# Optimization experiments

Hardware: AMD Instinct MI355X
Metric: run time of the kernel (lower is better)

## Reference

```python
import math
import jax, jax.numpy as jnp
from jax import lax

D_MODEL = 1024
BATCH = 8
SEQ = 2048
DEPTH = 2
DEC_BATCH = 128
DEC_SEQ = 1
PAST_LEN = 16384

N_EVEN = (DEPTH + 1) // 2
N_ODD = DEPTH // 2
RMS_EPS = 1e-6
NORM_EPS = 1e-5

RET_HEADS = 4
RET_DK = D_MODEL // RET_HEADS // 2
RET_DV = D_MODEL // RET_HEADS
RET_QK_WIDTH = RET_HEADS * RET_DK
RET_V_WIDTH = RET_HEADS * RET_DV
RET_CHUNK = 128
ROPE_BASE = 10000.0

S5_GROUP = 16
S5_WIDTH = D_MODEL
S5_GROUPS = S5_WIDTH // S5_GROUP
S5_STATE = 64
S5_DT_MIN = 1e-3
S5_DT_MAX = 1e-1

HG_HEAD_DIM = 128
HG_WIDTH = D_MODEL
HG_HEADS = HG_WIDTH // HG_HEAD_DIM
HG_CHUNK = 64

MIX0_WIDTH = RET_V_WIDTH + S5_WIDTH
IN0_WIDTH = 2 * RET_QK_WIDTH + 2 * RET_V_WIDTH + 2 * S5_WIDTH
SPLIT0 = (RET_QK_WIDTH, 2 * RET_QK_WIDTH, 2 * RET_QK_WIDTH + RET_V_WIDTH,
          2 * RET_QK_WIDTH + 2 * RET_V_WIDTH, 2 * RET_QK_WIDTH + 2 * RET_V_WIDTH + S5_WIDTH)
IN1_WIDTH = 4 * HG_WIDTH


def rms_norm(x, w):
    x32 = x.astype(jnp.float32)
    y = x32 * lax.rsqrt(jnp.mean(x32 * x32, axis=-1, keepdims=True) + RMS_EPS)
    return y.astype(x.dtype) * w


def head_group_norm(o, w):
    mu = jnp.mean(o, axis=-1, keepdims=True)
    c = o - mu
    y = c * lax.rsqrt(jnp.mean(c * c, axis=-1, keepdims=True) + NORM_EPS)
    return y.reshape(o.shape[0], o.shape[1], -1) * w.astype(jnp.float32)


def head_rms_norm(o, w):
    y = o * lax.rsqrt(jnp.mean(o * o, axis=-1, keepdims=True) + RMS_EPS)
    return y.reshape(o.shape[0], o.shape[1], -1) * w.astype(jnp.float32)


def rotary(x, pos):
    half = x.shape[-1] // 2
    inv = ROPE_BASE ** (-jnp.arange(half, dtype=jnp.float32) / half)
    ang = pos.astype(jnp.float32)[:, None] * inv[None, :]
    cos = jnp.cos(ang)[None, :, None, :]
    sin = jnp.sin(ang)[None, :, None, :]
    x1, x2 = x[..., :half], x[..., half:]
    return jnp.concatenate([x1 * cos - x2 * sin, x1 * sin + x2 * cos], axis=-1)


def retention(q, k, v, s0):
    bsz, t, nh, _ = q.shape
    dv = v.shape[-1]
    blk = math.gcd(t, RET_CHUNK)
    nblk = t // blk
    log_gamma = jnp.log1p(-jnp.exp2(-5.0 - jnp.arange(nh, dtype=jnp.float32)))
    idx = jnp.arange(blk, dtype=jnp.float32)
    diff = idx[:, None] - idx[None, :]
    decay_mask = jnp.where(diff >= 0, jnp.exp(log_gamma[:, None, None] * jnp.maximum(diff, 0.0)), 0.0)
    q_decay = jnp.exp(log_gamma[:, None] * (idx + 1.0))[:, :, None]
    k_decay = jnp.exp(log_gamma[:, None] * (blk - 1.0 - idx))[:, :, None]
    blk_decay = jnp.exp(log_gamma * blk)[:, None, None]

    def to_blocks(a):
        return a.reshape(bsz, nblk, blk, nh, a.shape[-1]).transpose(1, 0, 3, 2, 4)

    def step(s, inp):
        qb, kb, vb = inp
        scores = jnp.einsum('bhld,bhmd->bhlm', qb, kb) * decay_mask
        o = (jnp.einsum('bhlm,bhme->bhle', scores, vb)
             + jnp.einsum('bhld,bhde->bhle', qb * q_decay, s))
        s = blk_decay * s + jnp.einsum('bhld,bhle->bhde', kb * k_decay, vb)
        return s, o

    s, o = lax.scan(step, s0, (to_blocks(q), to_blocks(k), to_blocks(v)))
    o = o.transpose(1, 0, 3, 2, 4).reshape(bsz, t, nh, dv)
    return o, s


def s5_scan(u, lam_re, lam_im, log_dt, b_re, b_im, c_re, c_im, d_skip, s0_re, s0_im):
    bsz, t, w = u.shape
    f32 = jnp.float32
    lam_re = lam_re.astype(f32); lam_im = lam_im.astype(f32)
    b_re = b_re.astype(f32); b_im = b_im.astype(f32)
    c_re = c_re.astype(f32); c_im = c_im.astype(f32)
    ug = u.reshape(bsz, t, S5_GROUPS, S5_GROUP).transpose(1, 0, 2, 3)
    dt = jnp.exp(log_dt.astype(f32))[:, None]
    mag = jnp.exp(lam_re * dt)
    ang = lam_im * dt
    lb_re = mag * jnp.cos(ang)
    lb_im = mag * jnp.sin(ang)
    nr = lb_re - 1.0
    den = lam_re * lam_re + lam_im * lam_im
    fac_re = (nr * lam_re + lb_im * lam_im) / den
    fac_im = (lb_im * lam_re - nr * lam_im) / den
    bb_re = fac_re[..., None] * b_re - fac_im[..., None] * b_im
    bb_im = fac_re[..., None] * b_im + fac_im[..., None] * b_re
    x_re = jnp.einsum('tbgc,gpc->tbgp', ug, bb_re)
    x_im = jnp.einsum('tbgc,gpc->tbgp', ug, bb_im)
    s0_re = s0_re.astype(f32); s0_im = s0_im.astype(f32)
    x_re = x_re.at[0].add(lb_re * s0_re - lb_im * s0_im)
    x_im = x_im.at[0].add(lb_re * s0_im + lb_im * s0_re)
    a_re = jnp.broadcast_to(lb_re, (t, 1, S5_GROUPS, S5_STATE))
    a_im = jnp.broadcast_to(lb_im, (t, 1, S5_GROUPS, S5_STATE))

    def combine(e1, e2):
        a1r, a1i, b1r, b1i = e1
        a2r, a2i, b2r, b2i = e2
        return (a2r * a1r - a2i * a1i, a2r * a1i + a2i * a1r,
                a2r * b1r - a2i * b1i + b2r, a2r * b1i + a2i * b1r + b2i)

    _, _, h_re, h_im = lax.associative_scan(combine, (a_re, a_im, x_re, x_im), axis=0)
    y = jnp.einsum('tbgp,gcp->tbgc', h_re, c_re) - jnp.einsum('tbgp,gcp->tbgc', h_im, c_im)
    y = y.transpose(1, 0, 2, 3).reshape(bsz, t, w) + d_skip.astype(f32) * u
    return y, h_re[-1], h_im[-1]


def hgrn2_chunkwise(q, log_f, k, i, s0):
    bsz, t, nh, dk = q.shape
    blk = math.gcd(t, HG_CHUNK)
    nblk = t // blk
    causal = jnp.tril(jnp.ones((blk, blk), dtype=bool))[:, :, None]

    def to_blocks(a):
        return a.reshape(bsz, nblk, blk, nh, a.shape[-1]).transpose(1, 0, 3, 2, 4)

    def step(s, inp):
        qb, fb, kb, ib = inp
        cum = jnp.cumsum(fb, axis=2)
        rel = cum[:, :, :, None, :] - cum[:, :, None, :, :]
        wdec = jnp.exp(jnp.where(causal, rel, -jnp.inf))
        att = jnp.einsum('bhld,bhlmd,bhmd->bhlm', qb, wdec, kb)
        o = (jnp.einsum('bhlm,bhme->bhle', att, ib)
             + jnp.einsum('bhld,bhde->bhle', qb * jnp.exp(cum), s))
        last = cum[:, :, -1:, :]
        s = (jnp.exp(last[:, :, 0, :])[..., None] * s
             + jnp.einsum('bhld,bhle->bhde', kb * jnp.exp(last - cum), ib))
        return s, o

    s, o = lax.scan(step, s0, (to_blocks(q), to_blocks(log_f), to_blocks(k), to_blocks(i)))
    o = o.transpose(1, 0, 3, 2, 4).reshape(bsz, t, nh, dk)
    return o, s


def hgrn_lower_bound(p, layer):
    sm = jax.nn.softmax(p.astype(jnp.float32), axis=0)
    return (jnp.cumsum(sm, axis=0) - sm[0])[layer]


def even_mixer(h, pos, s_ret, s5_re0, s5_im0, w_in, gn_w, lam_re, lam_im, log_dt,
               b_re, b_im, c_re, c_im, d_skip, glu_w, glu_b, w_out):
    bsz, t, _ = h.shape
    f32 = jnp.float32
    z = h @ w_in
    q, k, v, g_a, u, g_b = jnp.split(z, SPLIT0, axis=-1)
    q = rotary(q.astype(f32).reshape(bsz, t, RET_HEADS, RET_DK), pos)
    k = rotary(k.astype(f32).reshape(bsz, t, RET_HEADS, RET_DK), pos) * (RET_DK ** -0.5)
    v = v.astype(f32).reshape(bsz, t, RET_HEADS, RET_DV)
    o_ret, s_ret_new = retention(q, k, v, s_ret.astype(f32))
    a_out = head_group_norm(o_ret, gn_w).astype(h.dtype) * jax.nn.silu(g_a)
    y5, s5_re_new, s5_im_new = s5_scan(u.astype(f32), lam_re, lam_im, log_dt, b_re, b_im,
                                       c_re, c_im, d_skip, s5_re0, s5_im0)
    y5 = jax.nn.gelu(y5).astype(h.dtype)
    y5 = y5 * jax.nn.sigmoid(y5 @ glu_w + glu_b)
    b_out = y5 * jax.nn.silu(g_b)
    out = jnp.concatenate([a_out, b_out], axis=-1) @ w_out
    return out, s_ret_new, s5_re_new, s5_im_new


def odd_mixer(h, s_hg, lower_bound, w_in, norm_w, w_out):
    bsz, t, _ = h.shape
    f32 = jnp.float32
    z = h @ w_in
    q, f_raw, i, g = jnp.split(z, 4, axis=-1)
    q = jax.nn.silu(q.astype(f32))
    f_gate = lower_bound + (1.0 - lower_bound) * jax.nn.sigmoid(f_raw.astype(f32))
    log_f = jnp.log(f_gate)
    k = 1.0 - f_gate
    shp = (bsz, t, HG_HEADS, HG_HEAD_DIM)
    o, s_new = hgrn2_chunkwise(q.reshape(shp), log_f.reshape(shp), k.reshape(shp),
                               i.astype(f32).reshape(shp), s_hg.astype(f32))
    o = head_rms_norm(o, norm_w).astype(h.dtype) * jax.nn.silu(g)
    return o @ w_out, s_new


def trunk(x, pos, ret_s, s5r_s, s5i_s, hg_s, weights):
    (norm_w, final_norm_w, w_in0, ret_gn_w, s5_lam_re, s5_lam_im, s5_log_dt, s5_b_re, s5_b_im,
     s5_c_re, s5_c_im, s5_d, s5_glu_w, s5_glu_b, w_out0, w_in1, hg_lower_bounds, hg_norm_w, w_out1) = weights
    new_ret, new_s5r, new_s5i, new_hg = [], [], [], []
    for layer in range(DEPTH):
        h = rms_norm(x, norm_w[layer])
        if layer % 2 == 0:
            e = layer // 2
            mix, sr, s5r, s5i = even_mixer(h, pos, ret_s[e], s5r_s[e], s5i_s[e], w_in0[e], ret_gn_w[e],
                                           s5_lam_re[e], s5_lam_im[e], s5_log_dt[e], s5_b_re[e], s5_b_im[e],
                                           s5_c_re[e], s5_c_im[e], s5_d[e], s5_glu_w[e], s5_glu_b[e], w_out0[e])
            new_ret.append(sr.astype(x.dtype))
            new_s5r.append(s5r.astype(x.dtype))
            new_s5i.append(s5i.astype(x.dtype))
        else:
            o_idx = layer // 2
            lb = hgrn_lower_bound(hg_lower_bounds, layer)
            mix, sh = odd_mixer(h, hg_s[o_idx], lb, w_in1[o_idx], hg_norm_w[o_idx], w_out1[o_idx])
            new_hg.append(sh.astype(x.dtype))
        x = x + mix
    y = rms_norm(x, final_norm_w)
    return y, jnp.stack(new_ret), jnp.stack(new_s5r), jnp.stack(new_s5i), jnp.stack(new_hg)


def setup_inputs(seed: int = 0) -> dict:
    key = jax.random.key(seed)
    ks = jax.random.split(key, 32)
    f32 = jnp.float32

    def nrm(k, shape, scale):
        return jax.random.normal(k, shape, f32) * scale

    n_idx = jnp.arange(S5_STATE, dtype=f32)
    return {
# ... rest of the reference not shown
```

## Files before the change

kernel.hip:

```cpp
#include <hip/hip_runtime.h>
#include <hip/hip_cooperative_groups.h>
#include <cstdio>
namespace cg = cooperative_groups;

#ifndef PH_MAX
#define PH_MAX 13
#endif
#ifndef COOP
#define COOP 1
#endif

typedef unsigned short bf16_t;
typedef short bf16x8 __attribute__((ext_vector_type(8)));
typedef float f32x4 __attribute__((ext_vector_type(4)));
typedef unsigned u32x4 __attribute__((ext_vector_type(4)));
typedef unsigned u32x2 __attribute__((ext_vector_type(2)));
#define LAS __attribute__((address_space(3)))
#define DEVI __device__ __forceinline__

constexpr int TT = 2048, NBP = 8, MP = 16384, MS = 128, DM = 1024;
constexpr size_t MiB = (size_t)1 << 20;
constexpr size_t O_YP = 0, O_YS = 16777216, O_RETP = 16908288, O_RETS = 17956864, O_S5RP = 34734080, O_S5IP = 34766848,
                 O_S5RS = 34799616, O_S5IS = 35323904, O_HGP = 35848192, O_HGS = 36896768;
constexpr size_t WS_WIN0T = 0, WS_BT1 = 10 * MiB, WS_KT = 18 * MiB, WS_WGLUT = 34 * MiB, WS_WOUT0T = 36 * MiB, WS_WIN1T = 40 * MiB,
                 WS_BT2 = 48 * MiB, WS_Q = 60 * MiB, WS_KN = 76 * MiB, WS_VT = 92 * MiB, WS_SGA = 124 * MiB, WS_SGB = 156 * MiB,
                 WS_A2 = 188 * MiB, WS_Y5 = 0, WS_X1B = 60 * MiB, WS_SG1 = 0, WS_Q1 = 96 * MiB, WS_CUM = 128 * MiB, WS_IT = 192 * MiB,
                 WS_HKV = 32 * MiB;
constexpr size_t WS_MISC = 240 * MiB;
constexpr size_t WS_WOUT1T = WS_MISC;
constexpr size_t WS_ROPE = WS_MISC + 2 * MiB;
constexpr size_t WS_SSQ1 = WS_ROPE + 1280 * 1024;
constexpr size_t WS_SSQ2 = WS_SSQ1 + MiB;
constexpr size_t WS_H0S = WS_SSQ2 + MiB;
constexpr size_t WS_ZS = WS_H0S + 512 * 1024;
constexpr size_t WS_Y5S = WS_ZS + 2560 * 1024;
constexpr size_t WS_MIX0S = WS_Y5S + 512 * 1024;
constexpr size_t WS_X1S = WS_MIX0S + MiB;
constexpr size_t WS_X1SB = WS_X1S + 512 * 1024;
constexpr size_t WS_Z1S = WS_X1SB + 512 * 1024;
constexpr size_t WS_O1S = WS_Z1S + 2 * MiB;
constexpr size_t WS_BBG = WS_O1S + 512 * 1024;
constexpr size_t WS_LAM1 = WS_BBG + 512 * 1024;
constexpr size_t WS_LAM16 = WS_LAM1 + 32 * 1024;
constexpr size_t WS_LB = WS_LAM16 + 32 * 1024;
constexpr size_t WS_SSQ1S = WS_LB + 4096;
constexpr size_t WS_SSQ2S = WS_SSQ1S + MiB;
constexpr size_t WS_END = WS_SSQ2S + MiB;
static_assert(WS_END <= 256 * MiB, "workspace overflow");

struct Params {
    const float *xp, *xs, *sret, *s5r, *s5i, *shg, *normw, *fnormw, *win0, *gnw, *lamre, *lamim, *logdt, *bre, *bim, *cre, *cim, *s5d,
        *gluw, *glub, *wout0, *win1, *hglb, *hgnw, *wout1;
    float* out;
    char* ws;
    int ph_lo, ph_hi;
};

DEVI bf16_t f2bf(float f) { unsigned u = __float_as_uint(f); u += 0x7FFFu + ((u >> 16) & 1u); return (bf16_t)(u >> 16); }
DEVI float bf2f(bf16_t b) { return __uint_as_float(((unsigned)b) << 16); }
DEVI unsigned pack2(float lo, float hi) { return (unsigned)f2bf(lo) | ((unsigned)f2bf(hi) << 16); }
DEVI float bflo(unsigned w) { return __uint_as_float(w << 16); }
DEVI float bfhi(unsigned w) { return __uint_as_float(w & 0xffff0000u); }
DEVI float sigm(float x) { return 1.f / (1.f + __expf(-x)); }
DEVI float silu_(float x) { return x * sigm(x); }
DEVI float gelu_(float x) { float u = 1.5957691216f * (x + 0.044715f * x * x * x); return x / (1.f + __expf(-u)); }
DEVI u32x2 pack4(f32x4 v) { u32x2 r; r.x = pack2(v[0], v[1]); r.y = pack2(v[2], v[3]); return r; }
DEVI float wave_sum(float v) {
#pragma unroll
    for (int o = 32; o > 0; o >>= 1) v += __shfl_xor(v, o);
    return v;
}
DEVI float grp16_sum(float v) { v += __shfl_xor(v, 1); v += __shfl_xor(v, 2); v += __shfl_xor(v, 4); v += __shfl_xor(v, 8); return v; }
DEVI f32x4 mfma16(bf16x8 a, bf16x8 b, f32x4 c) { return __builtin_amdgcn_mfma_f32_16x16x32_bf16(a, b, c, 0, 0, 0); }
DEVI float row_rstd16(const float* ssq, size_t row) {
    const f32x4 a = *(const f32x4*)(ssq + row * 4), b = *(const f32x4*)(ssq + (MP + row) * 4), c = *(const f32x4*)(ssq + (2 * (size_t)MP + row) * 4), d = *(const f32x4*)(ssq + (3 * (size_t)MP + row) * 4);
    float s = (a[0] + a[1] + a[2] + a[3]) + (b[0] + b[1] + b[2] + b[3]) + (c[0] + c[1] + c[2] + c[3]) + (d[0] + d[1] + d[2] + d[3]);
    return rsqrtf(s * (1.0f / 1024.0f) + 1e-6f);
}

constexpr int BM = 256, BK = 64, HALF = 128, HTB = HALF * BK * 2, NXCD = 8, WGM = 8;
DEVI int lds_byte(int r, int c) { const int st = (r >> 4) * 2 + (c >> 5), rr = r & 15, cc = c & 31, ob = rr * 64 + cc * 2; return st * 1024 + (ob ^ (((ob >> 9) & 1) << 5)); }
DEVI void stage_rc(int b, int& R, int& C) { const int st = b / 1024, sb = b % 1024, swz = sb ^ (((sb >> 9) & 1) << 5); R = (st >> 1) * 16 + swz / 64; C = (st & 1) * 32 + (swz % 64) / 2; }

enum { K_Q = 0, K_K, K_VT, K_GA, K_U, K_GB, K_SIN0, K_E5, K_Y5, K_GLU, K_SGLU, K_OUT0, K_SOUT0, K_Q1, K_F, K_IT, K_G1, K_SIN1, K_OUT1, K_SOUT1 };
enum { L_IN0 = 0, L_IN0S, L_GA, L_GB, L_GLU, L_GLUS, L_OUT0, L_OUT0S, L_IN1, L_IN1S, L_OUT1, L_OUT1S };

struct Unit { const char* a; const char* b; int kind, pm, pn; };

DEVI void static_order(int L, int nM, int nN, int& pm, int& pn) {
    const int nwg = nM * nN; int wgid = L;
    { const int q = nwg / NXCD, r = nwg % NXCD, xcd = wgid % NXCD, off = wgid / NXCD; wgid = (xcd < r ? xcd * (q + 1) : r * (q + 1) + (xcd - r) * q) + off; }
    const int nig = WGM * nN, gid = wgid / nig, fm = gid * WGM, gsz = (nM - fm) < WGM ? (nM - fm) : WGM;
    pm = fm + ((wgid % nig) % gsz); pn = (wgid % nig) / gsz;
}

struct Sched {
    int list, G, c; char* wsp; float* outp;
    DEVI bool next(int i, Unit& u) const {
        const int L = i * G + c; const char* ws = wsp;
        switch (list) {
        case L_IN0: {
            if (L >= 1280) return false; int pm, pn; static_order(L, 64, 20, pm, pn); u.pm = pm; u.pn = pn;
            const char* h0 = (const char*)(outp + O_RETS);
            if (pn >= 4 && pn < 8) { u.kind = K_VT; u.a = ws + WS_WIN0T + (size_t)(1024 + 256 * (pn - 4)) * 2048; u.b = h0 + (size_t)pm * 256 * 2048; }
            else { u.kind = pn < 2 ? K_Q : pn < 4 ? K_K : pn < 12 ? K_GA : pn < 16 ? K_U : K_GB; u.a = h0 + (size_t)pm * 256 * 2048; u.b = ws + WS_WIN0T + (size_t)pn * 256 * 2048; }
            return true; }
        case L_IN0S: if (L >= 20) return false; u.pm = 0; u.pn = L; u.kind = K_SIN0; u.a = ws + WS_H0S; u.b = ws + WS_WIN0T + (size_t)L * 256 * 2048; return true;
        case L_GA: if (L >= 256) return false; u.pm = L & 3; u.pn = L >> 2; u.kind = K_E5; u.a = ws + WS_A2 + ((size_t)(L >> 2) * 1024 + (L & 3) * 256) * 768; u.b = ws + WS_BT1 + (size_t)(L >> 2) * 256 * 512; return true;
        case L_GB: if (L >= 256) return false; u.pm = L & 3; u.pn = L >> 2; u.kind = K_Y5; u.a = ws + WS_A2 + ((size_t)(L >> 2) * 1024 + (L & 3) * 256) * 768; u.b = ws + WS_BT2 + (size_t)(L >> 2) * 256 * 768; return true;
        case L_GLU: { if (L >= 256) return false; int pm, pn; static_order(L, 64, 4, pm, pn); u.pm = pm; u.pn = pn; u.kind = K_GLU; u.a = ws + WS_Y5 + (size_t)pm * 256 * 32; u.b = ws + WS_WGLUT + (size_t)pn * 256 * 2048; return true; }
        case L_GLUS: if (L >= 4) return false; u.pm = 0; u.pn = L; u.kind = K_SGLU; u.a = ws + WS_Y5S; u.b = ws + WS_WGLUT + (size_t)L * 256 * 2048; return true;
        case L_OUT0: { if (L >= 256) return false; int pm, pn; static_order(L, 64, 4, pm, pn); u.pm = pm; u.pn = pn; u.kind = K_OUT0; u.a = (const char*)(outp + O_HGS) + (size_t)pm * 256 * 4096; u.b = ws + WS_WOUT0T + (size_t)pn * 256 * 4096; return true; }
        case L_OUT0S: if (L >= 4) return false; u.pm = 0; u.pn = L; u.kind = K_SOUT0; u.a = ws + WS_MIX0S; u.b = ws + WS_WOUT0T + (size_t)L * 256 * 4096; return true;
        case L_IN1: {
            if (L >= 1024) return false; int pm, pn; static_order(L, 64, 16, pm, pn); u.pm = pm; u.pn = pn;
            if (pn >= 8 && pn < 12) { u.kind = K_IT; u.a = ws + WS_WIN1T + (size_t)(256 * pn) * 2048; u.b = ws + WS_X1B + (size_t)pm * 256 * 2048; }
            else { u.kind = pn < 4 ? K_Q1 : pn < 8 ? K_F : K_G1; u.a = ws + WS_X1B + (size_t)pm * 256 * 2048; u.b = ws + WS_WIN1T + (size_t)pn * 256 * 2048; }
            return true; }
        case L_IN1S: if (L >= 16) return false; u.pm = 0; u.pn = L; u.kind = K_SIN1; u.a = ws + WS_X1SB; u.b = ws + WS_WIN1T + (size_t)L * 256 * 2048; return true;
        case L_OUT1: { if (L >= 256) return false; int pm, pn; static_order(L, 64, 4, pm, pn); u.pm = pm; u.pn = pn; u.kind = K_OUT1; u.a = ws + WS_Q1 + (size_t)pm * 256 * 2048; u.b = ws + WS_WOUT1T + (size_t)pn * 256 * 2048; return true; }
        case L_OUT1S: if (L >= 4) return false; u.pm = 0; u.pn = L; u.kind = K_SOUT1; u.a = ws + WS_O1S; u.b = ws + WS_WOUT1T + (size_t)L * 256 * 2048; return true;
        }
        return false;
    }
};

DEVI void epilogue(const Params& p, const f32x4 (&acc)[2][2][4][2], const Unit& u, int wr, int wc, int fr, int fq) {
    char* ws = p.ws;
    const int kind = u.kind;
    if (kind == K_Q || kind == K_K) {
        const float* rope = (const float*)(ws + WS_ROPE);
// ... 432 lines not shown
        s = wave_sum(s);
        const float r = rsqrtf(s * (1.0f / 1024.0f) + 1e-6f);
#pragma unroll
        for (int i = 0; i < 4; ++i) { const f32x4 w = *(const f32x4*)(p.normw + i * 256 + lane * 4); *(u32x2*)(d + i * 256 + lane * 4) = pack4(v[i] * r * w); }
    }
    for (int i = bid * 512 + tid; i < 128 * 1024 / 8; i += G * 512) {
        const u32x4 z = {0u, 0u, 0u, 0u};
        *(u32x4*)((bf16_t*)(ws + WS_Y5S) + 128 * 1024 + (size_t)i * 8) = z;
        *(u32x4*)((bf16_t*)(ws + WS_X1SB) + 128 * 1024 + (size_t)i * 8) = z;
        *(u32x4*)((bf16_t*)(ws + WS_O1S) + 128 * 1024 + (size_t)i * 8) = z;
        *(u32x4*)((bf16_t*)(ws + WS_MIX0S) + 128 * 2048 + (size_t)i * 16) = z;
        *(u32x4*)((bf16_t*)(ws + WS_MIX0S) + 128 * 2048 + (size_t)i * 16 + 8) = z;
    }
    float* rope = (float*)(ws + WS_ROPE);
    for (int i = bid * 512 + tid; i < 2049 * 64; i += G * 512) {
        const int pr = i >> 6, j = i & 63; const double pos = pr == 2048 ? 16384.0 : (double)pr;
        const double inv = exp2(-(double)j * (13.287712379549449 / 64.0));
        const double rev = pos * inv * 0.15915494309189535; const double fr = rev - floor(rev); const double a = fr * 6.283185307179586;
        rope[pr * 128 + j] = (float)cos(a); rope[pr * 128 + 64 + j] = (float)sin(a);
    }
    float* lb = (float*)(ws + WS_LB);
    for (int i = bid * 512 + tid; i < 1024; i += G * 512) lb[i] = 1.f / (1.f + expf(p.hglb[i] - p.hglb[1024 + i]));
}

DEVI float ret_lg(int h) { return log1pf(-exp2f(-5.0f - (float)h)); }

DEVI void phase_R1(const int TIDX, const int BIDX, bf16_t* L, const Params& p) {
    const int tid = TIDX, wid = tid >> 6, lane = tid & 63, r16 = lane & 15, g = lane >> 4;
    const bf16_t* kt = (const bf16_t*)(p.ws + WS_KT); const bf16_t* vt = (const bf16_t*)(p.ws + WS_VT);
    float* kvt = p.out + O_YP;
    for (int it = BIDX; it < 512; it += gridDim.x) {
        const int bh = it >> 4, c = it & 15, h = bh & 3, t0 = c * 128; const float lg = ret_lg(h);
        __syncthreads();
        { const int d = tid >> 2, seg = tid & 3;
#pragma unroll
          for (int q = 0; q < 4; ++q) {
              const int l0 = seg * 32 + q * 8;
              const u32x4 v = *(const u32x4*)(kt + ((size_t)bh * 128 + d) * 2048 + t0 + l0);
              u32x4 o; const unsigned* vv = (const unsigned*)&v; unsigned* oo = (unsigned*)&o;
#pragma unroll
              for (int j = 0; j < 4; ++j) oo[j] = pack2(bflo(vv[j]) * __expf(lg * (float)(127 - l0 - 2 * j)), bfhi(vv[j]) * __expf(lg * (float)(126 - l0 - 2 * j)));
              *(u32x4*)(L + d * 136 + l0) = o; } }
        __syncthreads();
        bf16x8 bfr[2][4];
#pragma unroll
        for (int ct = 0; ct < 2; ++ct)
#pragma unroll
            for (int kk = 0; kk < 4; ++kk) bfr[ct][kk] = *(const bf16x8*)(vt + ((size_t)bh * 256 + wid * 32 + ct * 16 + r16) * 2048 + t0 + kk * 32 + g * 8);
#pragma unroll
        for (int rt = 0; rt < 8; ++rt) {
            f32x4 a0 = {0.f, 0.f, 0.f, 0.f}, a1 = a0;
#pragma unroll
            for (int kk = 0; kk < 4; ++kk) { const bf16x8 a = *(const bf16x8*)(L + (rt * 16 + r16) * 136 + kk * 32 + g * 8); a0 = mfma16(a, bfr[0][kk], a0); a1 = mfma16(a, bfr[1][kk], a1); }
            float* d0 = kvt + (((size_t)bh * 16 + c) * 256 + wid * 32 + r16) * 128 + rt * 16 + g * 4;
            *(f32x4*)d0 = a0; *(f32x4*)(d0 + 16 * 128) = a1;
        }
    }
}

DEVI void phase_R2(const int TIDX, const int BIDX, const Params& p) {
    float* kvt = p.out + O_YP;
    for (int i = BIDX * 512 + TIDX; i < 32 * 256 * 16; i += gridDim.x * 512) {
        const int q = i & 15, e = (i >> 4) & 255, bh = i >> 12, h = bh & 3; const float dec = __expf(ret_lg(h) * 128.f);
        f32x4 s0 = {0.f, 0.f, 0.f, 0.f}, s1 = s0;
#pragma unroll 4
        for (int c = 0; c < 16; ++c) {
            float* ptr = kvt + (((size_t)bh * 16 + c) * 256 + e) * 128 + q * 8;
            const f32x4 v0 = *(const f32x4*)ptr, v1 = *(const f32x4*)(ptr + 4);
            u32x4 o; o.x = pack2(s0[0], s0[1]); o.y = pack2(s0[2], s0[3]); o.z = pack2(s1[0], s1[1]); o.w = pack2(s1[2], s1[3]);
            *(u32x4*)ptr = o;
            s0 = s0 * dec + v0; s1 = s1 * dec + v1;
        }
        float* o = p.out + O_RETP + ((size_t)bh * 128 + q * 8) * 256 + e;
#pragma unroll
        for (int j = 0; j < 4; ++j) { o[(size_t)j * 256] = s0[j]; o[(size_t)(j + 4) * 256] = s1[j]; }
    }
}

DEVI void phase_R3(const int TIDX, const int BIDX, bf16_t* L, const Params& p) {
    const int tid = TIDX, wid = tid >> 6, lane = tid & 63, r16 = lane & 15, g = lane >> 4;
    const bf16_t* Q = (const bf16_t*)(p.ws + WS_Q); const bf16_t* KN = (const bf16_t*)(p.ws + WS_KN); const bf16_t* vt = (const bf16_t*)(p.ws + WS_VT);
    const bf16_t* sga = (const bf16_t*)(p.ws + WS_SGA); bf16_t* mix = (bf16_t*)(p.out + O_HGS);
    const float* kvt = p.out + O_YP;
    bf16_t* strip = L + wid * 16 * 136;
    for (int it = BIDX; it < 512; it += gridDim.x) {
        const int bh = it >> 4, c = it & 15, h = bh & 3, b = bh >> 2, l0 = wid * 16; const size_t tok0 = (size_t)b * 2048 + c * 128; const float lg = ret_lg(h);
        bf16x8 qa[4];
#pragma unroll
        for (int kk = 0; kk < 4; ++kk) qa[kk] = *(const bf16x8*)(Q + (tok0 + l0 + r16) * 512 + h * 128 + kk * 32 + g * 8);
        __syncthreads();
        for (int j = 0; j < 8; ++j) {
            f32x4 s = {0.f, 0.f, 0.f, 0.f};
            if (j <= wid) {
#pragma unroll
                for (int kk = 0; kk < 4; ++kk) s = mfma16(qa[kk], *(const bf16x8*)(KN + (tok0 + j * 16 + r16) * 512 + h * 128 + kk * 32 + g * 8), s);
            }
#pragma unroll
            for (int r = 0; r < 4; ++r) {
                const int li = l0 + g * 4 + r, mi = j * 16 + r16; const float v = (j <= wid && li >= mi) ? s[r] * __expf(lg * (float)(li - mi)) : 0.f;
                strip[(g * 4 + r) * 136 + mi] = f2bf(v);
            }
        }
        f32x4 acc[16];
#pragma unroll
        for (int jt = 0; jt < 16; ++jt) acc[jt] = (f32x4){0.f, 0.f, 0.f, 0.f};
        if (c > 0) {
            const float* sb = kvt + ((size_t)bh * 16 + c) * 256 * 128;
#pragma unroll
            for (int jt = 0; jt < 16; ++jt)
#pragma unroll
                for (int kk = 0; kk < 4; ++kk) acc[jt] = mfma16(qa[kk], *(const bf16x8*)(sb + (size_t)(jt * 16 + r16) * 128 + kk * 32 + g * 8), acc[jt]);
            float qd[4];
#pragma unroll
            for (int r = 0; r < 4; ++r) qd[r] = __expf(lg * (float)(l0 + g * 4 + r + 1));
#pragma unroll
            for (int jt = 0; jt < 16; ++jt)
#pragma unroll
                for (int r = 0; r < 4; ++r) acc[jt][r] *= qd[r];
        }
        __syncthreads();
        for (int kk = 0; kk <= (wid >> 1); ++kk) {
            const bf16x8 a = *(const bf16x8*)(strip + r16 * 136 + kk * 32 + g * 8);
#pragma unroll
            for (int jt = 0; jt < 16; ++jt) acc[jt] = mfma16(a, *(const bf16x8*)(vt + ((size_t)bh * 256 + jt * 16 + r16) * 2048 + c * 128 + kk * 32 + g * 8), acc[jt]);
        }
        float mu[4], rs[4];
#pragma unroll
        for (int r = 0; r < 4; ++r) {
            float s = 0.f;
#pragma unroll
            for (int jt = 0; jt < 16; ++jt) s += acc[jt][r];
            s = grp16_sum(s); mu[r] = s * (1.f / 256.f);
            float q = 0.f;
#pragma unroll
            for (int jt = 0; jt < 16; ++jt) { const float d = acc[jt][r] - mu[r]; q += d * d; }
            q = grp16_sum(q); rs[r] = rsqrtf(q * (1.f / 256.f) + 1e-5f);
        }
#pragma unroll
        for (int jt = 0; jt < 16; ++jt) {
            const int e = jt * 16 + r16; const float gw = p.gnw[h * 256 + e];
#pragma unroll
            for (int r = 0; r < 4; ++r) {
                const size_t token = tok0 + l0 + g * 4 + r;
                const float v = (acc[jt][r] - mu[r]) * rs[r] * gw * bf2f(sga[token * 1024 + h * 256 + e]);
                mix[token * 2048 + h * 256 + e] = f2bf(v);
            }
        }
    }
}

DEVI void phase_s5scan(const int TIDX, const int BIDX, const Params& p) {
    const int wid = TIDX >> 6, lane = TIDX & 63;
    const float* e5 = p.out + O_HGS; bf16_t* a2 = (bf16_t*)(p.ws + WS_A2); const float* lam16 = (const float*)(p.ws + WS_LAM16);
    for (int it = BIDX * 8 + wid; it < 512; it += gridDim.x * 8) {
        const int b = it >> 6, g = it & 63;
        const float ar = lam16[(g * 64 + lane) * 2], ai = lam16[(g * 64 + lane) * 2 + 1];
        float hr = 0.f, hi = 0.f;
        for (int jb = 0; jb < 128; jb += 16) {
            float er[16], ei[16];
#pragma unroll
            for (int j = 0; j < 16; ++j) { const float* ep = e5 + ((size_t)g * 1024 + b * 128 + jb + j) * 128; er[j] = ep[lane]; ei[j] = ep[64 + lane]; }
#pragma unroll
            for (int j = 0; j < 16; ++j) {
                bf16_t* hp = a2 + ((size_t)g * 1024 + b * 128 + jb + j) * 384 + 256;
                hp[lane] = f2bf(hr); hp[64 + lane] = f2bf(hi);
                const float nr = ar * hr - ai * hi + er[j], ni = ar * hi + ai * hr + ei[j];
                hr = nr; hi = ni;
            }
        }
        p.out[O_S5RP + (size_t)(b * 64 + g) * 64 + lane] = hr; p.out[O_S5IP + (size_t)(b * 64 + g) * 64 + lane] = hi;
    }
}

DEVI void phase_H1(const int TIDX, const int BIDX, bf16_t* L, const Params& p) {
    const int tid = TIDX, wid = tid >> 6, lane = tid & 63, r16 = lane & 15, g = lane >> 4;
    float* cum = (float*)(p.ws + WS_CUM); const bf16_t* itp = (const bf16_t*)(p.ws + WS_IT); float* hkv = (float*)(p.ws + WS_HKV);
    float* tot = (float*)(L + 128 * 136);
    for (int it = BIDX; it < 1024; it += gridDim.x) {
        const int bh = it >> 4, c = it & 15, h = bh & 7, b = bh >> 3; const size_t tok0 = (size_t)b * 2048 + c * 128;
        const int d = tid & 127, part = tid >> 7;
        float* col = cum + (tok0 + part * 32) * 1024 + h * 128 + d;
        float lf[32]; float s = 0.f;
#pragma unroll
        for (int l = 0; l < 32; ++l) { lf[l] = col[(size_t)l * 1024]; s += lf[l]; }
        __syncthreads();
        tot[part * 128 + d] = s;
        __syncthreads();
        float off = 0.f, last = 0.f;
#pragma unroll
        for (int pp = 0; pp < 4; ++pp) { const float t = tot[pp * 128 + d]; if (pp < part) off += t; last += t; }
        float cc = off;
#pragma unroll
        for (int l = 0; l < 32; ++l) {
            cc += lf[l]; col[(size_t)l * 1024] = cc;
            L[d * 136 + part * 32 + l] = f2bf((1.f - __expf(lf[l])) * __expf(last - cc));
        }
        __syncthreads();
        bf16x8 bfr[4];
#pragma unroll
        for (int kk = 0; kk < 4; ++kk) bfr[kk] = *(const bf16x8*)(itp + ((size_t)bh * 128 + wid * 16 + r16) * 2048 + c * 128 + kk * 32 + g * 8);
#pragma unroll
        for (int rt = 0; rt < 8; ++rt) {
            f32x4 a0 = {0.f, 0.f, 0.f, 0.f};
#pragma unroll
            for (int kk = 0; kk < 4; ++kk) a0 = mfma16(*(const bf16x8*)(L + (rt * 16 + r16) * 136 + kk * 32 + g * 8), bfr[kk], a0);
            *(f32x4*)(hkv + (((size_t)bh * 16 + c) * 128 + wid * 16 + r16) * 128 + rt * 16 + g * 4) = a0;
        }
    }
}

DEVI void phase_H2(const int TIDX, const int BIDX, const Params& p) {
    float* hkv = (float*)(p.ws + WS_HKV); const float* cum = (const float*)(p.ws + WS_CUM);
    for (int i = BIDX * 512 + TIDX; i < 64 * 128 * 16; i += gridDim.x * 512) {
        const int q = i & 15, e = (i >> 4) & 127, bh = i >> 11, h = bh & 7, b = bh >> 3;
        f32x4 s0 = {0.f, 0.f, 0.f, 0.f}, s1 = s0;
#pragma unroll 4
        for (int c = 0; c < 16; ++c) {
            float* ptr = hkv + (((size_t)bh * 16 + c) * 128 + e) * 128 + q * 8;
            const float* lp = cum + ((size_t)b * 2048 + c * 128 + 127) * 1024 + h * 128 + q * 8;
            const f32x4 v0 = *(const f32x4*)ptr, v1 = *(const f32x4*)(ptr + 4), d0 = *(const f32x4*)lp, d1 = *(const f32x4*)(lp + 4);
            u32x4 o; o.x = pack2(s0[0], s0[1]); o.y = pack2(s0[2], s0[3]); o.z = pack2(s1[0], s1[1]); o.w = pack2(s1[2], s1[3]);
            *(u32x4*)ptr = o;
#pragma unroll
            for (int j = 0; j < 4; ++j) { s0[j] = s0[j] * __expf(d0[j]) + v0[j]; s1[j] = s1[j] * __expf(d1[j]) + v1[j]; }
        }
        float* o = p.out + O_HGP + ((size_t)bh * 128 + q * 8) * 128 + e;
#pragma unroll
        for (int j = 0; j < 4; ++j) { o[(size_t)j * 128] = s0[j]; o[(size_t)(j + 4) * 128] = s1[j]; }
    }
}
// ... 105 lines not shown
            if (lane == c) mine = v + p.s5d[g * 16 + c] * u[c];
        }
        if (lane < 16) y5s[(size_t)b * 1024 + g * 16 + lane] = f2bf(gelu_(mine));
    }
}

DEVI void phase_sret(const int TIDX, const int BIDX, float* L, const Params& p) {
    const int tid = TIDX, lane = tid & 63, wid = tid >> 6;
    const float* zs = (const float*)(p.ws + WS_ZS); bf16_t* mix = (bf16_t*)(p.ws + WS_MIX0S);
    float* qs = L; float* ks = L + 128; float* red = L + 256; float* st = L + 768;
    for (int it = BIDX; it < 512; it += gridDim.x) {
        const int b = it >> 2, h = it & 3, e = tid & 255, half = tid >> 8; const float gam = 1.0f - exp2f(-5.0f - (float)h);
        __syncthreads();
        if (tid < 128) qs[tid] = zs[(size_t)b * 5120 + h * 128 + tid]; else if (tid < 256) ks[tid - 128] = zs[(size_t)b * 5120 + 512 + h * 128 + tid - 128];
        const float v = zs[(size_t)b * 5120 + 1024 + h * 256 + e];
        __syncthreads();
        const float* s0 = p.sret + ((size_t)it * 128 + half * 64) * 256 + e; float* so = p.out + O_RETS + ((size_t)it * 128 + half * 64) * 256 + e;
        float o = 0.f;
#pragma unroll 8
        for (int d = 0; d < 64; ++d) { const float s = gam * s0[(size_t)d * 256] + ks[half * 64 + d] * v; so[(size_t)d * 256] = s; o += qs[half * 64 + d] * s; }
        red[tid] = o;
        __syncthreads();
        float tot = 0.f;
        if (tid < 256) { tot = red[tid] + red[tid + 256]; const float s = wave_sum(tot); if (lane == 0) st[wid] = s; }
        __syncthreads();
        const float mu = (st[0] + st[1] + st[2] + st[3]) * (1.f / 256.f);
        __syncthreads();
        if (tid < 256) { const float dd = tot - mu; const float s = wave_sum(dd * dd); if (lane == 0) st[wid] = s; }
        __syncthreads();
        const float rs = rsqrtf((st[0] + st[1] + st[2] + st[3]) * (1.f / 256.f) + 1e-5f);
        if (tid < 256) mix[(size_t)b * 2048 + h * 256 + e] = f2bf((tot - mu) * rs * p.gnw[h * 256 + e] * zs[(size_t)b * 5120 + 2048 + h * 256 + e]);
    }
}

DEVI void phase_shg(const int TIDX, const int BIDX, float* L, const Params& p) {
    const int tid = TIDX, lane = tid & 63, wid = tid >> 6;
    const float* z1 = (const float*)(p.ws + WS_Z1S); bf16_t* o1s = (bf16_t*)(p.ws + WS_O1S);
    float* qs = L; float* fs = L + 128; float* red = L + 256; float* st = L + 768;
    for (int it = BIDX; it < 1024; it += gridDim.x) {
        const int b = it >> 3, h = it & 7, e = tid & 127, qt = tid >> 7;
        __syncthreads();
        if (tid < 128) qs[tid] = z1[(size_t)b * 4096 + h * 128 + tid]; else if (tid < 256) fs[tid - 128] = z1[(size_t)b * 4096 + 1024 + h * 128 + tid - 128];
        const float iv = z1[(size_t)b * 4096 + 2048 + h * 128 + e];
        __syncthreads();
        const float* s0 = p.shg + ((size_t)it * 128 + qt * 32) * 128 + e; float* so = p.out + O_HGS + ((size_t)it * 128 + qt * 32) * 128 + e;
        float o = 0.f;
#pragma unroll 8
        for (int d = 0; d < 32; ++d) { const float f = fs[qt * 32 + d]; const float s = f * s0[(size_t)d * 128] + (1.f - f) * iv; so[(size_t)d * 128] = s; o += qs[qt * 32 + d] * s; }
        red[tid] = o;
        __syncthreads();
        float tot = 0.f;
        if (tid < 128) { tot = red[tid] + red[tid + 128] + red[tid + 256] + red[tid + 384]; const float s = wave_sum(tot * tot); if (lane == 0) st[wid] = s; }
        __syncthreads();
        const float rs = rsqrtf((st[0] + st[1]) * (1.f / 128.f) + 1e-6f);
        if (tid < 128) o1s[(size_t)b * 1024 + h * 128 + e] = f2bf(tot * rs * p.hgnw[h * 128 + e] * z1[(size_t)b * 4096 + 3072 + h * 128 + e]);
    }
}

DEVI void phase_final(const int TIDX, const int BIDX, const Params& p) {
    const int wid = TIDX >> 6, lane = TIDX & 63;
    for (int row = BIDX * 8 + wid; row < MP + MS; row += gridDim.x * 8) {
        const bool smp = row >= MP; const size_t r = smp ? row - MP : row;
        float* x = p.out + (smp ? O_YS : O_YP) + r * 1024;
        f32x4 v[4]; float s = 0.f;
#pragma unroll
        for (int i = 0; i < 4; ++i) { v[i] = *(const f32x4*)(x + i * 256 + lane * 4); s += v[i][0] * v[i][0] + v[i][1] * v[i][1] + v[i][2] * v[i][2] + v[i][3] * v[i][3]; }
        s = wave_sum(s);
        const float rs = rsqrtf(s * (1.0f / 1024.0f) + 1e-6f);
#pragma unroll
        for (int i = 0; i < 4; ++i) { const f32x4 w = *(const f32x4*)(p.fnormw + i * 256 + lane * 4); *(f32x4*)(x + i * 256 + lane * 4) = v[i] * rs * w; }
    }
}

#define GRID_SYNC() do { asm volatile("s_waitcnt vmcnt(0) lgkmcnt(0)" ::: "memory"); __syncthreads(); if (threadIdx.x == 0) { __builtin_amdgcn_fence(__ATOMIC_RELEASE, ""); asm volatile("s_waitcnt vmcnt(0)" ::: "memory"); } \
    cg::this_grid().sync(); \
    if (threadIdx.x == 0) { __builtin_amdgcn_fence(__ATOMIC_ACQUIRE, ""); asm volatile("s_waitcnt vmcnt(0)" ::: "memory"); } __syncthreads(); } while (0)
constexpr int NPHASE = 13;
__global__ void __launch_bounds__(512, 2) mega(Params p0) {
    extern __shared__ __attribute__((aligned(16))) unsigned char shm[];
    LAS unsigned char* lds = (LAS unsigned char*)shm;
    const int G = gridDim.x;
#define OPQ int oz; asm volatile("s_mov_b32 %0, 0" : "=s"(oz)); int ozv; asm volatile("v_mov_b32 %0, 0" : "=v"(ozv)); \
    Params p = p0; p.ws = p0.ws + oz; p.out = p0.out + oz; const int TIDX = threadIdx.x + ozv, BIDX = blockIdx.x + oz; (void)TIDX; (void)BIDX;
    int ph_start = p0.ph_lo;
    if (ph_start == 0) {
        { OPQ phase_prep(TIDX, BIDX, (float*)shm, p); }
#if COOP
        GRID_SYNC();
#endif
        ph_start = 1;
    }
    for (int ph = ph_start; ph < p0.ph_hi; ++ph) {
        int la = -1, lb = -1, K = 1024, lda = 1024, ldb = 1024;
        switch (ph) {
        case 1: la = L_IN0; lb = L_IN0S; break;
        case 2: la = L_GA; K = 256; lda = 384; ldb = 256; break;
        case 4: la = L_GB; K = 384; lda = 384; ldb = 384; break;
        case 5: la = L_GLU; lb = L_GLUS; break;
        case 6: la = L_OUT0; lb = L_OUT0S; K = 2048; lda = 2048; ldb = 2048; break;
        case 7: la = L_IN1; lb = L_IN1S; break;
        case 11: la = L_OUT1; lb = L_OUT1S; break;
        default: break;
        }
        for (int jj = 0; jj < 2; ++jj) {
            const int l = jj ? lb : la;
            if (l < 0) continue;
            OPQ
            Sched S; S.list = l; S.G = G; S.c = jj ? G - 1 - BIDX : BIDX; S.wsp = p.ws; S.outp = p.out;
            gemm_phase(TIDX, lds, K, lda, ldb, l == L_GLU, S, p);
        }
        __syncthreads();
        switch (ph) {
        case 2: { { OPQ phase_R1(TIDX, BIDX, (bf16_t*)shm, p); } __syncthreads(); { OPQ phase_sret(TIDX, BIDX, (float*)shm, p); } { OPQ phase_ss5(TIDX, BIDX, p); } } break;
        case 3: { { OPQ phase_s5scan(TIDX, BIDX, p); } { OPQ phase_R2(TIDX, BIDX, p); } } break;
        case 4: { OPQ phase_R3(TIDX, BIDX, (bf16_t*)shm, p); } break;
        case 8: { { OPQ phase_H1(TIDX, BIDX, (bf16_t*)shm, p); } __syncthreads(); { OPQ phase_shg(TIDX, BIDX, (float*)shm, p); } } break;
        case 9: { OPQ phase_H2(TIDX, BIDX, p); } break;
        case 10: { OPQ phase_H3(TIDX, BIDX, (bf16_t*)shm, p); } break;
        case 12: { OPQ phase_final(TIDX, BIDX, p); } break;
        default: break;
        }
#if COOP
        if (ph + 1 < p0.ph_hi) GRID_SYNC();
#endif
    }
}

extern "C" void kernel_launch(void* const* d_in, const int* in_sizes, int n_in, void* d_out, int out_size, void* d_ws, size_t ws_size, hipStream_t stream) {
    constexpr size_t kDynLds = 131072;
    static int grid_blocks = 0;
    if (!grid_blocks) {
        hipFuncSetAttribute((const void*)mega, hipFuncAttributeMaxDynamicSharedMemorySize, (int)kDynLds);
        int dev = 0, cus = 0, per_cu = 0;
        hipGetDevice(&dev);
        hipDeviceGetAttribute(&cus, hipDeviceAttributeMultiprocessorCount, dev);
        hipOccupancyMaxActiveBlocksPerMultiprocessor(&per_cu, mega, 512, kDynLds);
        if (per_cu < 1) per_cu = 1;
        grid_blocks = cus;
        if (grid_blocks > 256) grid_blocks = 256;
    }
    Params p{};
    const float** f = (const float**)&p;
    for (int i = 0; i < 25; ++i) f[i] = (const float*)d_in[i];
    p.out = (float*)d_out; p.ws = (char*)d_ws;
#if COOP
    p.ph_lo = 0; p.ph_hi = PH_MAX;
    void* args[] = {&p};
    hipError_t e = hipLaunchCooperativeKernel((const void*)mega, dim3(grid_blocks), dim3(512), args, kDynLds, stream);
    if (e != hipSuccess) fprintf(stderr, "cooperative launch failed: %s (grid %d)\n", hipGetErrorString(e), grid_blocks);
#else
    for (int ph = 0; ph < NPHASE; ++ph) {
        p.ph_lo = ph; p.ph_hi = ph + 1;
        hipLaunchKernelGGL(mega, dim3(grid_blocks), dim3(512), kDynLds, stream, p);
    }
#endif
}
```

Baseline: 2.017 ms.

## Repartition retention intra-chunk output by column tiles and remap GEMM tiles per XCD

The retention output phase now gives each wave a 32-column slice of the value dimension across all 128 rows instead of a 16-row strip across all 256 columns. The decay-weighted score matrix goes into shared LDS, and group-norm statistics are reduced across waves through LDS using a one-pass sum and sum-of-squares. Separately, each block reads its hardware XCC id and takes a per-XCC rank from an atomic counter, then uses it to remap GEMM tile assignment so neighbouring tiles share an XCD's L2. This adds a memset, atomics and extra LDS syncs, and the one-pass variance can lose some precision.

```diff
diff --git a/kernel.hip b/kernel.hip
--- a/kernel.hip
+++ b/kernel.hip
@@ -46,7 +46,8 @@
 constexpr size_t WS_SSQ1S = WS_LB + 4096;
 constexpr size_t WS_SSQ2S = WS_SSQ1S + MiB;
 constexpr size_t WS_END = WS_SSQ2S + MiB;
-static_assert(WS_END <= 256 * MiB, "workspace overflow");
+constexpr size_t WS_XCNT = WS_END;
+static_assert(WS_XCNT + 1024 <= 256 * MiB, "workspace overflow");
 
 struct Params {
     const float *xp, *xs, *sret, *s5r, *s5i, *shg, *normw, *fnormw, *win0, *gnw, *lamre, *lamim, *logdt, *bre, *bim, *cre, *cim, *s5d,
@@ -645,7 +646,9 @@
     const bf16_t* Q = (const bf16_t*)(p.ws + WS_Q); const bf16_t* KN = (const bf16_t*)(p.ws + WS_KN); const bf16_t* vt = (const bf16_t*)(p.ws + WS_VT);
     const bf16_t* sga = (const bf16_t*)(p.ws + WS_SGA); bf16_t* mix = (bf16_t*)(p.out + O_HGS);
     const float* kvt = p.out + O_YP;
-    bf16_t* strip = L + wid * 16 * 136;
+    bf16_t* S = L;
+    float* st = (float*)(L + 128 * 136);
+    float* mr = st + 128 * 16;
     for (int it = BIDX; it < 512; it += gridDim.x) {
         const int bh = it >> 4, c = it & 15, h = bh & 3, b = bh >> 2, l0 = wid * 16; const size_t tok0 = (size_t)b * 2048 + c * 128; const float lg = ret_lg(h);
         bf16x8 qa[4];
@@ -653,62 +656,84 @@
         for (int kk = 0; kk < 4; ++kk) qa[kk] = *(const bf16x8*)(Q + (tok0 + l0 + r16) * 512 + h * 128 + kk * 32 + g * 8);
         __syncthreads();
         for (int j = 0; j < 8; ++j) {
-            f32x4 s = {0.f, 0.f, 0.f, 0.f};
+            f32x4 sc = {0.f, 0.f, 0.f, 0.f};
             if (j <= wid) {
 #pragma unroll
-                for (int kk = 0; kk < 4; ++kk) s = mfma16(qa[kk], *(const bf16x8*)(KN + (tok0 + j * 16 + r16) * 512 + h * 128 + kk * 32 + g * 8), s);
+                for (int kk = 0; kk < 4; ++kk) sc = mfma16(qa[kk], *(const bf16x8*)(KN + (tok0 + j * 16 + r16) * 512 + h * 128 + kk * 32 + g * 8), sc);
             }
 #pragma unroll
             for (int r = 0; r < 4; ++r) {
-                const int li = l0 + g * 4 + r, mi = j * 16 + r16; const float v = (j <= wid && li >= mi) ? s[r] * __expf(lg * (float)(li - mi)) : 0.f;
-                strip[(g * 4 + r) * 136 + mi] = f2bf(v);
-            }
-        }
-        f32x4 acc[16];
-#pragma unroll
-        for (int jt = 0; jt < 16; ++jt) acc[jt] = (f32x4){0.f, 0.f, 0.f, 0.f};
+                const int li = l0 + g * 4 + r, mi = j * 16 + r16; const float v = (j <= wid && li >= mi) ? sc[r] * __expf(lg * (float)(li - mi)) : 0.f;
+                S[li * 136 + mi] = f2bf(v);
+            }
+        }
+        f32x4 acc[8][2];
+#pragma unroll
+        for (int rt = 0; rt < 8; ++rt) { acc[rt][0] = (f32x4){0.f, 0.f, 0.f, 0.f}; acc[rt][1] = (f32x4){0.f, 0.f, 0.f, 0.f}; }
         if (c > 0) {
-            const float* sb = kvt + ((size_t)bh * 16 + c) * 256 * 128;
-#pragma unroll
-            for (int jt = 0; jt < 16; ++jt)
-#pragma unroll
-                for (int kk = 0; kk < 4; ++kk) acc[jt] = mfma16(qa[kk], *(const bf16x8*)(sb + (size_t)(jt * 16 + r16) * 128 + kk * 32 + g * 8), acc[jt]);
-            float qd[4];
-#pragma unroll
-            for (int r = 0; r < 4; ++r) qd[r] = __expf(lg * (float)(l0 + g * 4 + r + 1));
-#pragma unroll
-            for (int jt = 0; jt < 16; ++jt)
-#pragma unroll
-                for (int r = 0; r < 4; ++r) acc[jt][r] *= qd[r];
-        }
-        __syncthreads();
-        for (int kk = 0; kk <= (wid >> 1); ++kk) {
-            const bf16x8 a = *(const bf16x8*)(strip + r16 * 136 + kk * 32 + g * 8);
-#pragma unroll
-            for (int jt = 0; jt < 16; ++jt) acc[jt] = mfma16(a, *(const bf16x8*)(vt + ((size_t)bh * 256 + jt * 16 + r16) * 2048 + c * 128 + kk * 32 + g * 8), acc[jt]);
-        }
-        float mu[4], rs[4];
-#pragma unroll
-        for (int r = 0; r < 4; ++r) {
-            float s = 0.f;
-#pragma unroll
-            for (int jt = 0; jt < 16; ++jt) s += acc[jt][r];
-            s = grp16_sum(s); mu[r] = s * (1.f / 256.f);
-            float q = 0.f;
-#pragma unroll
-            for (int jt = 0; jt < 16; ++jt) { const float d = acc[jt][r] - mu[r]; q += d * d; }
-            q = grp16_sum(q); rs[r] = rsqrtf(q * (1.f / 256.f) + 1e-5f);
-        }
-#pragma unroll
-        for (int jt = 0; jt < 16; ++jt) {
-            const int e = jt * 16 + r16; const float gw = p.gnw[h * 256 + e];
+            bf16x8 bs[2][4];
+#pragma unroll
+            for (int ct = 0; ct < 2; ++ct)
+#pragma unroll
+                for (int kk = 0; kk < 4; ++kk) bs[ct][kk] = *(const bf16x8*)(kvt + (((size_t)bh * 16 + c) * 256 + wid * 32 + ct * 16 + r16) * 128 + kk * 32 + g * 8);
+#pragma unroll
+            for (int rt = 0; rt < 8; ++rt) {
+                f32x4 a0 = {0.f, 0.f, 0.f, 0.f}, a1 = a0;
+#pragma unroll
+                for (int kk = 0; kk < 4; ++kk) {
+                    const bf16x8 q = *(const bf16x8*)(Q + (tok0 + rt * 16 + r16) * 512 + h * 128 + kk * 32 + g * 8);
+                    a0 = mfma16(q, bs[0][kk], a0); a1 = mfma16(q, bs[1][kk], a1);
+                }
+#pragma unroll
+                for (int r = 0; r < 4; ++r) { const float qd = __expf(lg * (float)(rt * 16 + g * 4 + r + 1)); a0[r] *= qd; a1[r] *= qd; }
+                acc[rt][0] = a0; acc[rt][1] = a1;
+                __builtin_amdgcn_sched_barrier(0);
+            }
+        }
+        bf16x8 bv[2][4];
+#pragma unroll
+        for (int ct = 0; ct < 2; ++ct)
+#pragma unroll
+            for (int kk = 0; kk < 4; ++kk) bv[ct][kk] = *(const bf16x8*)(vt + ((size_t)bh * 256 + wid * 32 + ct * 16 + r16) * 2048 + c * 128 + kk * 32 + g * 8);
+        __syncthreads();
+#pragma unroll
+        for (int rt = 0; rt < 8; ++rt) {
+            f32x4 a0 = acc[rt][0], a1 = acc[rt][1];
+#pragma unroll
+            for (int kk = 0; kk < 4; ++kk) {
+                if (kk <= (rt >> 1)) {
+                    const bf16x8 a = *(const bf16x8*)(S + (rt * 16 + r16) * 136 + kk * 32 + g * 8);
+                    a0 = mfma16(a, bv[0][kk], a0); a1 = mfma16(a, bv[1][kk], a1);
+                }
+            }
+            acc[rt][0] = a0; acc[rt][1] = a1;
 #pragma unroll
             for (int r = 0; r < 4; ++r) {
-                const size_t token = tok0 + l0 + g * 4 + r;
-                const float v = (acc[jt][r] - mu[r]) * rs[r] * gw * bf2f(sga[token * 1024 + h * 256 + e]);
-                mix[token * 2048 + h * 256 + e] = f2bf(v);
-            }
-        }
+                float s1 = a0[r] + a1[r], s2 = a0[r] * a0[r] + a1[r] * a1[r];
+                s1 = grp16_sum(s1); s2 = grp16_sum(s2);
+                if (r16 == 0) { st[((rt * 16 + g * 4 + r) * 8 + wid) * 2] = s1; st[((rt * 16 + g * 4 + r) * 8 + wid) * 2 + 1] = s2; }
+            }
+            __builtin_amdgcn_sched_barrier(0);
+        }
+        __syncthreads();
+        if (tid < 128) {
+            float s1 = 0.f, s2 = 0.f;
+#pragma unroll
+            for (int w = 0; w < 8; ++w) { s1 += st[(tid * 8 + w) * 2]; s2 += st[(tid * 8 + w) * 2 + 1]; }
+            const float mu = s1 * (1.f / 256.f), var = fmaxf(s2 * (1.f / 256.f) - mu * mu, 0.f);
+            mr[tid * 2] = mu; mr[tid * 2 + 1] = rsqrtf(var + 1e-5f);
+        }
+        __syncthreads();
+        const float gw0 = p.gnw[h * 256 + wid * 32 + r16], gw1 = p.gnw[h * 256 + wid * 32 + 16 + r16];
+#pragma unroll
+        for (int rt = 0; rt < 8; ++rt)
+#pragma unroll
+            for (int r = 0; r < 4; ++r) {
+                const int row = rt * 16 + g * 4 + r; const size_t token = tok0 + row; const float mu = mr[row * 2], rs = mr[row * 2 + 1];
+                const size_t o = token * 1024 + h * 256 + wid * 32 + r16;
+                const float v0 = (acc[rt][0][r] - mu) * rs * gw0 * bf2f(sga[o]), v1 = (acc[rt][1][r] - mu) * rs * gw1 * bf2f(sga[o + 16]);
+                mix[token * 2048 + h * 256 + wid * 32 + r16] = f2bf(v0); mix[token * 2048 + h * 256 + wid * 32 + 16 + r16] = f2bf(v1);
+            }
     }
 }
 
@@ -980,11 +1005,28 @@
     const int G = gridDim.x;
 #define OPQ int oz; asm volatile("s_mov_b32 %0, 0" : "=s"(oz)); int ozv; asm volatile("v_mov_b32 %0, 0" : "=v"(ozv)); \
     Params p = p0; p.ws = p0.ws + oz; p.out = p0.out + oz; const int TIDX = threadIdx.x + ozv, BIDX = blockIdx.x + oz; (void)TIDX; (void)BIDX;
+    int my_xcc, my_rank;
+    {
+        int* sh = (int*)shm;
+        if (threadIdx.x == 0) {
+            const unsigned x = (unsigned)__builtin_amdgcn_s_getreg((3 << 11) | 20) & 7u;
+            sh[0] = (int)x; sh[1] = (int)__hip_atomic_fetch_add((unsigned*)(p0.ws + WS_XCNT) + x * 32, 1u, __ATOMIC_RELAXED, __HIP_MEMORY_SCOPE_AGENT);
+        }
+        __syncthreads();
+        my_xcc = __builtin_amdgcn_readfirstlane(sh[0]); my_rank = __builtin_amdgcn_readfirstlane(sh[1]);
+        __syncthreads();
+    }
+    int gc = blockIdx.x;
     int ph_start = p0.ph_lo;
     if (ph_start == 0) {
         { OPQ phase_prep(TIDX, BIDX, (float*)shm, p); }
 #if COOP
         GRID_SYNC();
+        {
+            bool ok = gridDim.x == 256;
+            for (int x = 0; x < 8; ++x) ok = ok && (__hip_atomic_load((unsigned*)(p0.ws + WS_XCNT) + x * 32, __ATOMIC_RELAXED, __HIP_MEMORY_SCOPE_AGENT) == 32u);
+            if (ok) gc = my_rank * 8 + my_xcc;
+        }
 #endif
         ph_start = 1;
     }
@@ -1004,7 +1046,7 @@
             const int l = jj ? lb : la;
             if (l < 0) continue;
             OPQ
-            Sched S; S.list = l; S.G = G; S.c = jj ? G - 1 - BIDX : BIDX; S.wsp = p.ws; S.outp = p.out;
+            Sched S; S.list = l; S.G = G; S.c = jj ? G - 1 - gc : gc + oz; S.wsp = p.ws; S.outp = p.out;
             gemm_phase(TIDX, lds, K, lda, ldb, l == L_GLU, S, p);
         }
         __syncthreads();
@@ -1043,6 +1085,7 @@
     p.out = (float*)d_out; p.ws = (char*)d_ws;
 #if COOP
     p.ph_lo = 0; p.ph_hi = PH_MAX;
+    hipMemsetAsync((char*)d_ws + WS_XCNT, 0, 1024, stream);
     void* args[] = {&p};
     hipError_t e = hipLaunchCooperativeKernel((const void*)mega, dim3(grid_blocks), dim3(512), args, kDynLds, stream);
     if (e != hipSuccess) fprintf(stderr, "cooperative launch failed: %s (grid %d)\n", hipGetErrorString(e), grid_blocks);
```

Measured after the change: 1.999 ms. Within noise of the previous version (-0.9%).
